# Performance work log

Hardware: AMD Instinct MI355X
Metric: run time of the kernel (lower is better)

## Reference

```python
"""One inference step of a 1-layer hybrid chunk-causal streaming encoder trunk.

Layer: x += W_o( sig(g_a) * W_ab(DiffAttn(h)) + sig(g_m) * W_mb(gMLP_SGU(h)) ),  h = RMSNorm(x)
       x += SwiGLU(RMSNorm(x))
One combined input projection w_in produces, per token: diff-attention q (H x 2 x DK),
k (H x 2 x DK), v (H x 2DK), gMLP u and v (GM_WIDTH each) and the two branch gates.
Differential attention uses per-head QK RMS-norm, a T5 relative-position bias table shared
by all layers, and the block-causal chunk mask (CHUNK = 64). The gMLP spatial gating unit
mixes positions inside 128-aligned chunks with a lower-triangular 128x128 matrix per
channel group.

Inputs:
  x_prompt (BATCH, SEQ, D_MODEL)            first SEQ frames of BATCH new streams
  x_sample (DEC_BATCH, DEC_SEQ, D_MODEL)    next DEC_SEQ frames of DEC_BATCH streams
  cache_k  (DEPTH, DEC_BATCH, PAST_LEN, N_HEADS, 2, DK)  QK-normed keys of both maps
  cache_v  (DEPTH, DEC_BATCH, PAST_LEN, N_HEADS, HEAD_DIM)
  weights (see setup_inputs)
Outputs (tuple):
  y_prompt      (BATCH, SEQ, D_MODEL)
  y_sample      (DEC_BATCH, DEC_SEQ, D_MODEL)
  new_k_prompt  (DEPTH, BATCH, SEQ, N_HEADS, 2, DK)
  new_v_prompt  (DEPTH, BATCH, SEQ, N_HEADS, HEAD_DIM)
  new_k_sample  (DEPTH, DEC_BATCH, DEC_SEQ, N_HEADS, 2, DK)
  new_v_sample  (DEPTH, DEC_BATCH, DEC_SEQ, N_HEADS, HEAD_DIM)
  new_gm_v_sample (DEPTH, DEC_BATCH, DEC_SEQ, GM_WIDTH)  normalised gMLP v rows of the
                  open 128-chunk started at PAST_LEN
"""
import math
import jax, jax.numpy as jnp
from jax import lax
import numpy as np

D_MODEL = 1024
BATCH = 16
SEQ = 2048
DEPTH = 1
DEC_BATCH = 32
DEC_SEQ = 64
PAST_LEN = 2048

CHUNK = 64
N_HEADS = 8
HEAD_DIM = D_MODEL // N_HEADS
DK = HEAD_DIM // 2
SCALE = DK ** -0.5
N_BUCKETS = 32
MAX_DIST = 128
Q_BLOCK = 128
GM_CHUNK = 128
GM_GROUPS = 8
GM_WIDTH = D_MODEL
GM_GROUP_DIM = GM_WIDTH // GM_GROUPS
D_FF = ((8 * D_MODEL // 3 + 255) // 256) * 256
Q_W = N_HEADS * 2 * DK
K_W = N_HEADS * 2 * DK
V_W = N_HEADS * HEAD_DIM
IN_SIZES = [Q_W, K_W, V_W, GM_WIDTH, GM_WIDTH, D_MODEL, D_MODEL]
IN_W = sum(IN_SIZES)
SPLITS = [int(s) for s in np.cumsum(IN_SIZES)[:-1]]
EPS = 1e-6
NEG = -1e30


def rms_norm(x, g):
    xf = x.astype(jnp.float32)
    y = xf * lax.rsqrt(jnp.mean(xf * xf, axis=-1, keepdims=True) + EPS)
    return (y * g.astype(jnp.float32)).astype(x.dtype)


def rel_bucket(rel):
    half = N_BUCKETS // 2
    max_exact = half // 2
    ret = jnp.where(rel > 0, half, 0)
    n = jnp.abs(rel)
    nf = jnp.maximum(n, 1).astype(jnp.float32)
    large = max_exact + (jnp.log(nf / max_exact) / math.log(MAX_DIST / max_exact)
                         * (half - max_exact)).astype(jnp.int32)
    large = jnp.minimum(large, half - 1)
    return ret + jnp.where(n < max_exact, n, large)


def rel_bias(table, q_pos, k_pos):
    bucket = rel_bucket(k_pos[None, :] - q_pos[:, None])
    return jnp.moveaxis(table[bucket].astype(jnp.float32), -1, 0)


def project_inputs(x, norm1_g, w_in, q_norm_g, k_norm_g, gm_norm_g):
    B, T, _ = x.shape
    h = rms_norm(x, norm1_g)
    q, k, v, gu, gv, ga, gg = jnp.split(h @ w_in, SPLITS, axis=-1)
    q = rms_norm(q.reshape(B, T, N_HEADS, 2, DK), q_norm_g)
    k = rms_norm(k.reshape(B, T, N_HEADS, 2, DK), k_norm_g)
    v = v.reshape(B, T, N_HEADS, HEAD_DIM)
    gu = jax.nn.gelu(gu)
    gv = rms_norm(jax.nn.gelu(gv), gm_norm_g)
    return q, k, v, gu, gv, ga, gg


def diff_lambda(lq1, lk1, lq2, lk2, lam_init):
    f = lambda a, b: jnp.exp(jnp.sum(a.astype(jnp.float32) * b.astype(jnp.float32)))
    return f(lq1, lk1) - f(lq2, lk2) + lam_init


def diff_attend(q, k, v, q_pos, k_pos, rel_table, lam, subln_g, lam_init):
    B, Tq = q.shape[:2]
    mask = (k_pos[None, :] // CHUNK) <= (q_pos[:, None] // CHUNK)
    bias = rel_bias(rel_table, q_pos, k_pos)
    s = jnp.einsum('bqhmd,bkhmd->bhmqk', q, k).astype(jnp.float32) * SCALE + bias[None, :, None]
    p = jax.nn.softmax(jnp.where(mask, s, NEG), axis=-1)
    a = p[:, :, 0] - lam * p[:, :, 1]
    o = jnp.einsum('bhqk,bkhd->bqhd', a.astype(v.dtype), v)
    o = rms_norm(o, subln_g) * (1.0 - lam_init)
    return o.reshape(B, Tq, N_HEADS * HEAD_DIM)


def prompt_attention(q, k, v, rel_table, lam, subln_g, lam_init):
    B, S = q.shape[:2]
    nb = S // Q_BLOCK
    qb = q.reshape(B, nb, Q_BLOCK, N_HEADS, 2, DK).swapaxes(0, 1)
    k_pos = jnp.arange(S)

    def one(args):
        q_blk, i = args
        q_pos = i * Q_BLOCK + jnp.arange(Q_BLOCK)
        return diff_attend(q_blk, k, v, q_pos, k_pos, rel_table, lam, subln_g, lam_init)

    o = lax.map(one, (qb, jnp.arange(nb)))
    return o.swapaxes(0, 1).reshape(B, S, V_W)


def gmlp_prompt(gu, gv, w_s, b):
    B, S, _ = gv.shape
    nc = S // GM_CHUNK
    vv = gv.reshape(B, nc, GM_CHUNK, GM_GROUPS, GM_GROUP_DIM)
    wm = (w_s * jnp.tril(jnp.ones((GM_CHUNK, GM_CHUNK), w_s.dtype))).astype(vv.dtype)
    z = jnp.einsum('gts,bnsgc->bntgc', wm, vv) + b.T[None, None, :, :, None].astype(vv.dtype)
    return gu * z.reshape(B, S, GM_WIDTH)


def gmlp_sample(gu, gv, w_s, b):
    B, T, _ = gv.shape
    wm = (w_s * jnp.tril(jnp.ones((GM_CHUNK, GM_CHUNK), w_s.dtype)))[:, :T, :T].astype(gv.dtype)
    z = jnp.einsum('gts,bsgc->btgc', wm, gv.reshape(B, T, GM_GROUPS, GM_GROUP_DIM))
    z = z + b[:, :T].T[None, :, :, None].astype(gv.dtype)
    return gu * z.reshape(B, T, GM_WIDTH)


def merge(attn, gm, ga, gg, w_ab, w_gb, w_out):
    y = jax.nn.sigmoid(ga) * (attn @ w_ab) + jax.nn.sigmoid(gg) * (gm @ w_gb)
    return y @ w_out


def swiglu_ffn(x, norm2_g, w_ffn_in, w_ffn_out):
    g, u = jnp.split(rms_norm(x, norm2_g) @ w_ffn_in, 2, axis=-1)
    return (jax.nn.silu(g) * u) @ w_ffn_out


def setup_inputs(seed: int = 0) -> dict:
    key = jax.random.key(seed)
    ks = jax.random.split(key, 24)
    nrm = lambda k, shape, s: jax.random.normal(k, shape, jnp.float32) * s
    gain = lambda k, shape: 1.0 + 0.02 * jax.random.normal(k, shape, jnp.float32)
    return {
        "x_prompt": nrm(ks[0], (BATCH, SEQ, D_MODEL), 1.0),
        "x_sample": nrm(ks[1], (DEC_BATCH, DEC_SEQ, D_MODEL), 1.0),
        "cache_k": nrm(ks[2], (DEPTH, DEC_BATCH, PAST_LEN, N_HEADS, 2, DK), 1.0),
        "cache_v": nrm(ks[3], (DEPTH, DEC_BATCH, PAST_LEN, N_HEADS, HEAD_DIM), 1.0),
        "rel_table": nrm(ks[4], (N_BUCKETS, N_HEADS), 0.5),
        "norm1_g": gain(ks[5], (DEPTH, D_MODEL)),
        "w_in": nrm(ks[6], (DEPTH, D_MODEL, IN_W), D_MODEL ** -0.5),
        "q_norm_g": gain(ks[7], (DEPTH, DK)),
        "k_norm_g": gain(ks[8], (DEPTH, DK)),
        "lambda_q1": nrm(ks[9], (DEPTH, DK), 0.1),
        "lambda_k1": nrm(ks[10], (DEPTH, DK), 0.1),
        "lambda_q2": nrm(ks[11], (DEPTH, DK), 0.1),
        "lambda_k2": nrm(ks[12], (DEPTH, DK), 0.1),
        "subln_g": gain(ks[13], (DEPTH, HEAD_DIM)),
        "gm_norm_g": gain(ks[14], (DEPTH, GM_WIDTH)),
        "gm_w_s": nrm(ks[15], (DEPTH, GM_GROUPS, GM_CHUNK, GM_CHUNK), GM_CHUNK ** -0.5),
        "gm_b": gain(ks[16], (DEPTH, GM_GROUPS, GM_CHUNK)),
        "w_attn_branch": nrm(ks[17], (DEPTH, V_W, D_MODEL), V_W ** -0.5),
        "w_gmlp_branch": nrm(ks[18], (DEPTH, GM_WIDTH, D_MODEL), GM_WIDTH ** -0.5),
        "w_out": nrm(ks[19], (DEPTH, D_MODEL, D_MODEL), D_MODEL ** -0.5),
        "norm2_g": gain(ks[20], (DEPTH, D_MODEL)),
        "w_ffn_in": nrm(ks[21], (DEPTH, D_MODEL, 2 * D_FF), D_MODEL ** -0.5),
        "w_ffn_out": nrm(ks[22], (DEPTH, D_FF, D_MODEL), D_FF ** -0.5),
    }


def reference(x_prompt, x_sample, cache_k, cache_v, rel_table, norm1_g, w_in, q_norm_g,
              k_norm_g, lambda_q1, lambda_k1, lambda_q2, lambda_k2, subln_g, gm_norm_g,
              gm_w_s, gm_b, w_attn_branch, w_gmlp_branch, w_out, norm2_g, w_ffn_in,
              w_ffn_out):
    xp, xs = x_prompt, x_sample
    past = cache_k.shape[2]
    T = xs.shape[1]
    kp_l, vp_l, ks_l, vs_l, gms_l = [], [], [], [], []
    for l in range(DEPTH):
        lam_init = 0.8 - 0.6 * math.exp(-0.3 * l)
        lam = diff_lambda(lambda_q1[l], lambda_k1[l], lambda_q2[l], lambda_k2[l], lam_init)

        q, k, v, gu, gv, ga, gg = project_inputs(xp, norm1_g[l], w_in[l], q_norm_g[l],
                                                 k_norm_g[l], gm_norm_g[l])
        att = prompt_attention(q, k, v, rel_table, lam, subln_g[l], lam_init)
        gm = gmlp_prompt(gu, gv, gm_w_s[l], gm_b[l])
        xp = xp + merge(att, gm, ga, gg, w_attn_branch[l], w_gmlp_branch[l], w_out[l])
        xp = xp + swiglu_ffn(xp, norm2_g[l], w_ffn_in[l], w_ffn_out[l])
        kp_l.append(k)
        vp_l.append(v)

        q, k, v, gu, gv, ga, gg = project_inputs(xs, norm1_g[l], w_in[l], q_norm_g[l],
                                                 k_norm_g[l], gm_norm_g[l])
        k_all = jnp.concatenate([cache_k[l].astype(k.dtype), k], axis=1)
        v_all = jnp.concatenate([cache_v[l].astype(v.dtype), v], axis=1)
        q_pos = past + jnp.arange(T)
        k_pos = jnp.arange(past + T)
        att = diff_attend(q, k_all, v_all, q_pos, k_pos, rel_table, lam, subln_g[l], lam_init)
        gm = gmlp_sample(gu, gv, gm_w_s[l], gm_b[l])
        xs = xs + merge(att, gm, ga, gg, w_attn_branch[l], w_gmlp_branch[l], w_out[l])
        xs = xs + swiglu_ffn(xs, norm2_g[l], w_ffn_in[l], w_ffn_out[l])
        ks_l.append(k)
        vs_l.append(v)
        gms_l.append(gv)

    new_k_prompt = jnp.stack(kp_l)
    new_v_prompt = jnp.stack(vp_l)
    new_k_sample = jnp.stack(ks_l)
    new_v_sample = jnp.stack(vs_l)
    new_gm_v_sample = jnp.stack(gms_l)
    return (xp, xs, new_k_prompt, new_v_prompt, new_k_sample, new_v_sample, new_gm_v_sample)
```

## Files before the change

kernel.hip:

```cpp
#include <hip/hip_runtime.h>
#include <hip/hip_cooperative_groups.h>
#include <cstdio>
#include <cstdint>
#include <type_traits>
namespace cg = cooperative_groups;
__device__ __forceinline__ int my_lane() { int l; asm volatile("v_mbcnt_lo_u32_b32 %0, -1, 0\n\tv_mbcnt_hi_u32_b32 %0, -1, %0" : "=v"(l)); return l; }
namespace pg8 {
#define PG8_LAS __attribute__((address_space(3)))
typedef unsigned short bf16_t;
typedef short bf16x8 __attribute__((ext_vector_type(8)));
typedef float f32x4 __attribute__((ext_vector_type(4)));
typedef float f32x2 __attribute__((ext_vector_type(2)));
typedef unsigned u32x4 __attribute__((ext_vector_type(4)));
typedef unsigned u32x2 __attribute__((ext_vector_type(2)));
constexpr int BM = 256, BK = 64, HALF = 128, HTB = HALF * BK * 2  , STAGE_BYTES = 8 * HTB, NXCD = 8, WGM = 8;

__host__ __device__ __forceinline__ int lds_byte(int r, int c) { const int st = (r >> 4) * 2 + (c >> 5), rr = r & 15, cc = c & 31, ob = rr * 64 + cc * 2; return st * 1024 + (ob ^ (((ob >> 9) & 1) << 5)); }
__host__ __device__ __forceinline__ void stage_rc(int b, int& R, int& C) { const int st = b / 1024, sb = b % 1024, swz = sb ^ (((sb >> 9) & 1) << 5); R = (st >> 1) * 16 + swz / 64; C = (st & 1) * 32 + (swz % 64) / 2; }
__host__ __device__ __forceinline__ int perm32(int rho) { const int n = rho >> 4, i = rho & 15; return 8 * (i >> 2) + 4 * n + (i & 3); }

struct Unit { int pm, pn; };
struct Gemm { const bf16_t* A; const bf16_t* Bt; int M, N, K; };

struct StaticOrder {
    int nM, nN, nwg, G, c;
    __host__ __device__ void init(int M, int N, int G_, int c_) { nM = M / BM; nN = N / BM; nwg = nM * nN; G = G_; c = c_; }
    __host__ __device__ bool next(int i, Unit& u) const {
        const long L = (long)i * G + c; if (L >= nwg) return false;
        int wgid = (int)L; { const int q = nwg / NXCD, r = nwg % NXCD, xcd = wgid % NXCD, off = wgid / NXCD; wgid = (xcd < r ? xcd * (q + 1) : r * (q + 1) + (xcd - r) * q) + off; }
        const int nig = WGM * nN, gid = wgid / nig, fm = gid * WGM, gsz = (nM - fm) < WGM ? (nM - fm) : WGM;
        u.pm = fm + ((wgid % nig) % gsz); u.pn = (wgid % nig) / gsz; return true;
    }
    __device__ __forceinline__ void a_ready(const Unit&) const {}
    __device__ __forceinline__ void done(const Unit&) const {}
};

__device__ __forceinline__ unsigned cvt_pk_bf16(float lo, float hi) { unsigned r; asm volatile("v_cvt_pk_bf16_f32 %0, %1, %2" : "=v"(r) : "v"(lo), "v"(hi)); return r; }
__device__ __forceinline__ float bf_lo(unsigned w) { return __uint_as_float(w << 16); }
__device__ __forceinline__ float bf_hi(unsigned w) { return __uint_as_float(w & 0xffff0000u); }

template <class Epi, class Sched, bool ALIGN_EPI = false, bool SP2 = false>
__device__ __forceinline__ void gemm_phase(PG8_LAS unsigned char* lds, const Gemm g, const Sched& S, const Epi& E, const int wid) {
    const int lane = my_lane(), tid = wid * 64 + lane, wr = wid >> 2, wc = wid & 3, fr = lane & 15, fq = lane >> 4;
    const int K = g.K, nt = K / BK;
    unsigned voffA[2], voffB[2];
#pragma unroll
    for (int i = 0; i < 2; ++i) { int R, C; stage_rc(tid * 16 + i * 8192, R, C); const int Rb = Epi::PERM ? ((R & ~31) + perm32(R & 31)) : R;
        voffA[i] = (unsigned)(R * K + C) * 2u; voffB[i] = (unsigned)(Rb * K + C) * 2u; }
    const size_t kstep = (size_t)(BK * 2);
    const size_t hstep = (size_t)HALF * K * 2;
    const size_t tstep = 2 * hstep;
    const unsigned ldsw = (unsigned)wid * 1024u;
    const int aoff = lds_byte(wr * 64 + fr, fq * 8), boff = lds_byte(wc * 32 + fr, fq * 8);
#define PG8_SA(b, h) (((b) * 2 + (h)) * HTB)
#define PG8_SB(b, h) ((4 + (b) * 2 + (h)) * HTB)
#define PG8_STAGE(bufoff, gbase, voff) do { _Pragma("unroll") for (int _i = 0; _i < 2; ++_i) \
        __builtin_amdgcn_global_load_lds((const unsigned*)((const char*)(gbase) + (voff)[_i]), (PG8_LAS unsigned*)(lds + (bufoff) + ldsw + _i * 8192), 16, 0, 0); } while (0)
#define PG8_LDA(dst, b, h) do { _Pragma("unroll") for (int m = 0; m < 4; ++m) _Pragma("unroll") for (int k = 0; k < 2; ++k) dst[m][k] = *(const PG8_LAS bf16x8*)(lds + PG8_SA(b, h) + aoff + m * 2048 + k * 1024); } while (0)
#define PG8_LDB(dst, b, h) do { _Pragma("unroll") for (int n = 0; n < 2; ++n) _Pragma("unroll") for (int k = 0; k < 2; ++k) dst[n][k] = *(const PG8_LAS bf16x8*)(lds + PG8_SB(b, h) + boff + n * 2048 + k * 1024); } while (0)
#define PG8_MMA(ai, bj, At, Bt) do { __builtin_amdgcn_s_setprio(1); _Pragma("unroll") for (int m = 0; m < 4; ++m) _Pragma("unroll") for (int n = 0; n < 2; ++n) _Pragma("unroll") for (int k = 0; k < 2; ++k) \
        acc[ai][bj][m][n] = __builtin_amdgcn_mfma_f32_16x16x32_bf16(Bt[n][k], At[m][k], acc[ai][bj][m][n], 0, 0, 0); __builtin_amdgcn_s_setprio(0); } while (0)
#define PG8_WAIT_V(n) asm volatile("s_waitcnt vmcnt(" #n ")" ::: "memory")
#define PG8_WAIT_L(n) asm volatile("s_waitcnt lgkmcnt(" #n ")" ::: "memory")
#define PG8_BAR __builtin_amdgcn_s_barrier()
#define PG8_SCHED __builtin_amdgcn_sched_barrier(0)
    Unit cur, nxt; int ui = 0;
    if (!S.next(0, cur)) return;
    f32x4 acc[2][2][4][2];
#pragma unroll
    for (int a = 0; a < 2; ++a)
#pragma unroll
        for (int b = 0; b < 2; ++b)
#pragma unroll
            for (int m = 0; m < 4; ++m)
#pragma unroll
                for (int n = 0; n < 2; ++n) acc[a][b][m][n] = (f32x4){0.f, 0.f, 0.f, 0.f};
    bf16x8 At[4][2], B0[2][2], B1[2][2];
    const char* cA = (const char*)g.A + (size_t)cur.pm * tstep; const char* cB = (const char*)g.Bt + (size_t)cur.pn * tstep;
    S.a_ready(cur);
    if constexpr (SP2) {
        PG8_STAGE(PG8_SB(0, 0), cB, voffB); PG8_STAGE(PG8_SB(0, 1), cB + hstep, voffB); PG8_STAGE(PG8_SA(0, 0), cA, voffA); PG8_STAGE(PG8_SA(0, 1), cA + hstep, voffA);
        if (wr == 1) PG8_BAR;
        PG8_WAIT_V(2); PG8_BAR;
        PG8_STAGE(PG8_SB(1, 0), cB + kstep, voffB); PG8_STAGE(PG8_SA(1, 0), cA + kstep, voffA); PG8_STAGE(PG8_SB(1, 1), cB + hstep + kstep, voffB);
        PG8_WAIT_V(6); PG8_BAR;
    } else {
        PG8_STAGE(PG8_SB(0, 0), cB, voffB); PG8_STAGE(PG8_SA(0, 0), cA, voffA); PG8_STAGE(PG8_SB(0, 1), cB + hstep, voffB); PG8_STAGE(PG8_SA(0, 1), cA + hstep, voffA);
        if (wr == 1) PG8_BAR;
        PG8_WAIT_V(4); PG8_BAR;
// ... 361 lines not shown
    bf16x8 b0 = *reinterpret_cast<const bf16x8*>(Ks + KSWZ(r32, cb));
    bf16x8 b1 = *reinterpret_cast<const bf16x8*>(Ks + KSWZ(32 + r32, cb));
    p0 = __builtin_amdgcn_mfma_f32_32x32x16_bf16(b0, qr[d0], p0, 0, 0, 0);
    p1 = __builtin_amdgcn_mfma_f32_32x32x16_bf16(b1, qr[d0], p1, 0, 0, 0); }
}
__device__ __forceinline__ int v_st(int k, int c) { const int kk = (k & ~0xC) | ((k & 4) << 1) | ((k & 8) >> 1); return ((kk >> 3) * 4 + (c >> 5)) * 512 + ((kk & 7) * 32 + (c & 31)) * 2; }
__device__ __forceinline__ int v_rd_base(int lane) { return ((lane & 3) << 3) | (((lane >> 2) & 3) << 6) | (((lane >> 4) & 1) << 5) | (((lane >> 5) & 1) << 8); }
constexpr int v_rd_off(int d0, int ks, int half) { return d0 * 512 + ks * 4096 + half * 2048; }
template <int OFF> __device__ __forceinline__ s16x4 tr_read(int vb) {
  s16x4 r; asm volatile("ds_read_b64_tr_b16 %0, %1 offset:%2" : "=&v"(r) : "v"(vb), "i"(OFF) : "memory"); return r;
}
template <int D0> __device__ __forceinline__ void pv_one(f32x16& od, int vb, bf16x8 pa0, bf16x8 pa1, bf16x8 pa2, bf16x8 pa3) {
  const s16x4 l0 = tr_read<v_rd_off(D0, 0, 0)>(vb), h0 = tr_read<v_rd_off(D0, 0, 1)>(vb), l1 = tr_read<v_rd_off(D0, 1, 0)>(vb), h1 = tr_read<v_rd_off(D0, 1, 1)>(vb);
  const s16x4 l2 = tr_read<v_rd_off(D0, 2, 0)>(vb), h2 = tr_read<v_rd_off(D0, 2, 1)>(vb), l3 = tr_read<v_rd_off(D0, 3, 0)>(vb), h3 = tr_read<v_rd_off(D0, 3, 1)>(vb);
  asm volatile("s_waitcnt lgkmcnt(0)" ::: "memory"); SBAR();
#define PK(L, H) (bf16x8){L[0], L[1], L[2], L[3], H[0], H[1], H[2], H[3]}
  od = __builtin_amdgcn_mfma_f32_32x32x16_bf16(pa0, PK(l0, h0), od, 0, 0, 0);
  od = __builtin_amdgcn_mfma_f32_32x32x16_bf16(pa1, PK(l1, h1), od, 0, 0, 0);
  od = __builtin_amdgcn_mfma_f32_32x32x16_bf16(pa2, PK(l2, h2), od, 0, 0, 0);
  od = __builtin_amdgcn_mfma_f32_32x32x16_bf16(pa3, PK(l3, h3), od, 0, 0, 0);
#undef PK
}
__device__ __forceinline__ void pv_d0(f32x16* o, int vb, bf16x8 pa0, bf16x8 pa1, bf16x8 pa2, bf16x8 pa3) {
  pv_one<0>(o[0], vb, pa0, pa1, pa2, pa3); pv_one<1>(o[1], vb, pa0, pa1, pa2, pa3); pv_one<2>(o[2], vb, pa0, pa1, pa2, pa3); pv_one<3>(o[3], vb, pa0, pa1, pa2, pa3);
}

struct AttnArgs {
  const bf16_t *qb, *kb, *vb;
  const float *cache_k, *cache_v;
  const float *newk, *newv;
  bf16_t* ag;
  const float* bias_tab;
  const float* lamp;
  const float* subln_g;
};

template <bool SAMPLE>
__device__ __forceinline__ void attn_unit(const AttnArgs& A, int b, int h, int qt, char* lds, const int wid) {
  using TK = typename std::conditional<SAMPLE, float, bf16_t>::type;
  using St = Stage<TK>;
  const int lane = my_lane(), tid = wid * 64 + lane, r32 = lane & 31, hi = lane >> 5;
  const int rg = wid >> 1, mp = wid & 1, rge = SAMPLE ? (rg & 1) : rg;
  const int NT = SAMPLE ? 34 : 2 * qt + 2;
  const int qpos0 = (SAMPLE ? PAST : qt * 128) + 32 * rge;
  const int rowq = (SAMPLE ? MP + b * DEC_SEQ : b * SEQ + qt * 128) + 32 * rge;
  const int vis_last = SAMPLE ? 32 : 2 * qt + (rg >> 1);
  bf16_t* V_lds = (bf16_t*)(lds + L_V); bf16_t* K_lds = (bf16_t*)(lds + L_K);
  float* ws = (float*)(lds + L_WS) + wid * 64; float* li_l = ws; float* al_l = ws + 32;
  float* bt = (float*)(lds + L_BT);
  if (tid < 192) bt[tid] = A.bias_tab[h * 192 + tid];
  float m_reg = NEGBIG, l_reg = 0; f32x16 o[4];
#pragma unroll
  for (int d = 0; d < 4; ++d)
#pragma unroll
    for (int r = 0; r < 16; ++r) o[d][r] = 0.f;
  bf16x8 qr[4];
  { const bf16_t* Qw = A.qb + (size_t)(rowq + r32) * 1024 + h * 128 + mp * 64 + hi * 8;
#pragma unroll
    for (int d0 = 0; d0 < 4; ++d0) qr[d0] = *reinterpret_cast<const bf16x8*>(Qw + d0 * 16); }
  const int sr = tid >> 4, sc = (tid & 15) * 8, vst0 = v_st(sr, sc), vst1 = v_st(32 + sr, sc);
  const int vb0 = (int)(uintptr_t)V_lds + v_rd_base(lane);
  const TK *kbase, *vbase;
  if constexpr (SAMPLE) { kbase = A.cache_k + (size_t)b * PAST * 1024 + h * 128; vbase = A.cache_v + (size_t)b * PAST * 1024 + h * 128; }
  else { kbase = (const TK*)A.kb + (size_t)b * SEQ * 1024 + h * 128; vbase = (const TK*)A.vb + (size_t)b * SEQ * 1024 + h * 128; }
  const float* nk = A.newk + (size_t)b * DEC_SEQ * 1024 + h * 128; const float* nv = A.newv + (size_t)b * DEC_SEQ * 1024 + h * 128;
  struct { typename St::T vs0, vs1, ks0, ks1; } sg;
#define KSRC(t) (SAMPLE ? (((t) < 32) ? (const TK*)(kbase + (size_t)(t) * KVBLK * 1024) : (const TK*)nk) : (const TK*)(kbase + (size_t)(t) * KVBLK * 1024))
#define VSRC(t) (SAMPLE ? (((t) < 32) ? (const TK*)(vbase + (size_t)(t) * KVBLK * 1024) : (const TK*)nv) : (const TK*)(vbase + (size_t)(t) * KVBLK * 1024))
#define SLOAD(t) do { const TK* kp_ = KSRC(t); const TK* vp_ = VSRC(t); \
    sg.vs0 = St::ld8(vp_ + (size_t)sr * 1024 + sc); sg.vs1 = St::ld8(vp_ + (size_t)(32 + sr) * 1024 + sc); \
    sg.ks0 = St::ld8(kp_ + (size_t)sr * 1024 + sc); sg.ks1 = St::ld8(kp_ + (size_t)(32 + sr) * 1024 + sc); } while (0)
#define SWRITE(bf) do { *(bf16x8*)((char*)V_lds + (bf) * SHM_V + vst0) = St::tobf(sg.vs0);          \
    *(bf16x8*)((char*)V_lds + (bf) * SHM_V + vst1) = St::tobf(sg.vs1); const int kc = sc * 2;               \
    *(bf16x8*)((char*)K_lds + (bf) * SHM_K + KSWZ(sr, kc)) = St::tobf(sg.ks0);                       \
    *(bf16x8*)((char*)K_lds + (bf) * SHM_K + KSWZ(32 + sr, kc)) = St::tobf(sg.ks1); } while (0)
#define RESC(a) do { if (__any((a) < 1.f)) { if (hi == 0) al_l[r32] = (a); asm volatile("s_waitcnt lgkmcnt(0)" ::: "memory"); \
    _Pragma("unroll") for (int d = 0; d < 4; ++d) _Pragma("unroll") for (int r = 0; r < 16; ++r) o[d][r] *= al_l[crow(r, hi)]; } } while (0)
#define T_MASKED(t) ((t) > vis_last)
#define T_FAR(t) (64 * (t) + 63 - qpos0 <= -91)
#define CINIT(t) ((!T_MASKED(t) && T_FAR(t)) ? bt0 : 0.f)
#define FIX(P0, P1, t) do { if (T_MASKED(t)) { _Pragma("unroll") for (int r = 0; r < 16; ++r) { P0[r] = NEGBIG; P1[r] = NEGBIG; } } \
    else if (!T_FAR(t)) { const int db_ = 64 * (t) - (qpos0 + r32) + 127; \
      _Pragma("unroll") for (int r = 0; r < 16; ++r) { const int i0_ = db_ + crow(r, hi); P0[r] += bt[i0_ < 0 ? 0 : i0_]; const int i1_ = i0_ + 32; P1[r] += bt[i1_ < 0 ? 0 : i1_]; } } } while (0)
  f32x16 pA0, pA1, pB0, pB1; float mnA, mnB, alA, alB; bf16x8 pa0, pa1, pa2, pa3;
  SLOAD(0); asm volatile("s_waitcnt vmcnt(0)" ::: "memory"); SWRITE(0); __syncthreads();
  const float bt0 = bt[0];
  qkt(pA0, pA1, (const char*)K_lds, qr, r32, hi, mp, CINIT(0)); FIX(pA0, pA1, 0); partialSM(pA0, pA1, m_reg, mnA, alA);
  SLOAD(1); asm volatile("s_waitcnt vmcnt(0)" ::: "memory"); SWRITE(1); __syncthreads();
  for (int j = 1; j + 1 < NT; j += 2) {
    SBAR(); qkt(pB0, pB1, (const char*)K_lds + SHM_K, qr, r32, hi, mp, CINIT(j)); FIX(pB0, pB1, j);
    finishSM(pA0, pA1, alA, l_reg, pa0, pa1, pa2, pa3); SBAR();
    SLOAD(j + 1); SBAR();
    pv_d0(o, vb0, pa0, pa1, pa2, pa3); partialSM(pB0, pB1, m_reg, mnB, alB);
    __syncthreads(); asm volatile("s_waitcnt vmcnt(0)" ::: "memory"); SWRITE(0);
    RESC(alB); __syncthreads();
    SBAR(); qkt(pA0, pA1, (const char*)K_lds, qr, r32, hi, mp, CINIT(j + 1)); FIX(pA0, pA1, j + 1);
    finishSM(pB0, pB1, alB, l_reg, pa0, pa1, pa2, pa3); SBAR();
    { const int tn = (j + 2 < NT) ? j + 2 : NT - 1; SLOAD(tn); } SBAR();
    pv_d0(o, vb0 + SHM_V, pa0, pa1, pa2, pa3); partialSM(pA0, pA1, m_reg, mnA, alA);
    __syncthreads(); asm volatile("s_waitcnt vmcnt(0)" ::: "memory"); SWRITE(1);
    RESC(alA); __syncthreads();
  }
  SBAR(); qkt(pB0, pB1, (const char*)K_lds + SHM_K, qr, r32, hi, mp, CINIT(NT - 1)); FIX(pB0, pB1, NT - 1);
  finishSM(pA0, pA1, alA, l_reg, pa0, pa1, pa2, pa3); SBAR();
  pv_d0(o, vb0, pa0, pa1, pa2, pa3); partialSM(pB0, pB1, m_reg, mnB, alB);
  __syncthreads(); RESC(alB);
  finishSM(pB0, pB1, alB, l_reg, pa0, pa1, pa2, pa3); SBAR();
  pv_d0(o, vb0 + SHM_V, pa0, pa1, pa2, pa3);
  if (hi == 0) li_l[r32] = l_reg; asm volatile("s_waitcnt lgkmcnt(0)" ::: "memory");
  const float lamv = mp ? A.lamp[0] : 1.f;
  float sc16[16];
#pragma unroll
  for (int r = 0; r < 16; ++r) sc16[r] = __builtin_amdgcn_rcpf(li_l[crow(r, hi)]) * lamv;
  __syncthreads();
  float* X = (float*)lds + rg * (32 * XS);
  if (mp == 1) {
#pragma unroll
    for (int r = 0; r < 16; ++r)
#pragma unroll
      for (int d0 = 0; d0 < 4; ++d0) X[crow(r, hi) * XS + d0 * 32 + r32] = o[d0][r] * sc16[r];
  }
  __syncthreads();
  if (mp == 0) {
#pragma unroll
    for (int r = 0; r < 16; ++r)
#pragma unroll
      for (int d0 = 0; d0 < 4; ++d0) { const int ix = crow(r, hi) * XS + d0 * 32 + r32; X[ix] = o[d0][r] * sc16[r] - X[ix]; }
    asm volatile("s_waitcnt lgkmcnt(0)" ::: "memory");
    const int row = lane >> 1, half = lane & 1;
    const f32x4* xr = (const f32x4*)(X + row * XS + 64 * half);
    f32x4 xv[16]; float ss = 0.f;
#pragma unroll
    for (int i = 0; i < 16; ++i) { xv[i] = xr[i]; ss += (xv[i][0] * xv[i][0] + xv[i][1] * xv[i][1]) + (xv[i][2] * xv[i][2] + xv[i][3] * xv[i][3]); }
    ss += __shfl_xor(ss, 1);
    const float rn = __builtin_amdgcn_rsqf(ss * (1.0f / 128.0f) + EPS) * (1.0f - LAM_INIT);
    if (!SAMPLE || rg < 2) {
      bf16_t* op = A.ag + (size_t)(rowq + row) * 2048 + h * 128 + 64 * half;
      const f32x4* gp = (const f32x4*)(A.subln_g + 64 * half);
#pragma unroll
      for (int i = 0; i < 8; ++i) { const f32x4 g0 = gp[2 * i], g1 = gp[2 * i + 1]; const f32x4 a0 = xv[2 * i] * g0 * rn, a1 = xv[2 * i + 1] * g1 * rn;
        u32x4 w = {cvtpk(a0[0], a0[1]), cvtpk(a0[2], a0[3]), cvtpk(a1[0], a1[1]), cvtpk(a1[2], a1[3])}; *(u32x4*)(op + 8 * i) = w; }
    }
  }
  __syncthreads();
#undef KSRC
#undef VSRC
#undef SLOAD
#undef SWRITE
#undef RESC
#undef T_MASKED
#undef T_FAR
#undef CINIT
#undef FIX
}

struct SguArgs {
  const bf16_t *gub, *gvb;
  const float* gvss;
  const bf16_t* wm;
  const float *gn, *gmb;
  bf16_t* ag;
  float* out;
};
constexpr int SG_WM = 0, SG_GT = 34816, SG_RS = 69632, SG_STR = 136;
__device__ __forceinline__ void sgu_item(const SguArgs& S, int row0, int g, bool samp, char* lds, const int wid) {
  const int lane = my_lane(), tid = wid * 64 + lane, r32 = lane & 31, hi = lane >> 5;
  const int T = samp ? 64 : 128;
  bf16_t* wmL = (bf16_t*)(lds + SG_WM); bf16_t* gvT = (bf16_t*)(lds + SG_GT); float* rsL = (float*)(lds + SG_RS);
  if (tid < 128) { float r = 0.f;
    if (tid < T) { const f32x4* sp = (const f32x4*)(S.gvss + (size_t)(row0 + tid) * 16); const f32x4 s0 = sp[0], s1 = sp[1], s2 = sp[2], s3 = sp[3];
      const float tot = ((s0[0] + s0[1]) + (s0[2] + s0[3])) + ((s1[0] + s1[1]) + (s1[2] + s1[3])) + ((s2[0] + s2[1]) + (s2[2] + s2[3])) + ((s3[0] + s3[1]) + (s3[2] + s3[3]));
      r = __builtin_amdgcn_rsqf(tot * (1.0f / 1024.0f) + EPS); }
    rsL[tid] = r; }
#pragma unroll
  for (int i = 0; i < 4; ++i) { const int ch = tid + 512 * i, rw = ch >> 4, c8 = (ch & 15) * 8;
    *(u32x4*)(wmL + rw * SG_STR + c8) = *(const u32x4*)(S.wm + (size_t)g * 16384 + rw * 128 + c8); }
  __syncthreads();
#pragma unroll 1
  for (int i = 0; i < 4; ++i) { const int ch = tid + 512 * i, s = ch >> 4, cc = (ch & 15) * 8;
    u32x4 x = {0u, 0u, 0u, 0u};
    if (s < T) x = *(const u32x4*)(S.gvb + (size_t)(row0 + s) * 1024 + g * 128 + cc);
    const float r = rsL[s];
    float f[8] = {__uint_as_float(x.x << 16) * r, __uint_as_float(x.x & 0xffff0000u) * r, __uint_as_float(x.y << 16) * r, __uint_as_float(x.y & 0xffff0000u) * r,
                  __uint_as_float(x.z << 16) * r, __uint_as_float(x.z & 0xffff0000u) * r, __uint_as_float(x.w << 16) * r, __uint_as_float(x.w & 0xffff0000u) * r};
#pragma unroll
    for (int j = 0; j < 8; j += 2) { const unsigned w = cvtpk(f[j], f[j + 1]); gvT[(cc + j) * SG_STR + s] = (bf16_t)(w & 0xffffu); gvT[(cc + j + 1) * SG_STR + s] = (bf16_t)(w >> 16); }
    if (samp && s < T) { const f32x4* gp = (const f32x4*)(S.gn + g * 128 + cc); const f32x4 g0 = gp[0], g1 = gp[1];
      float* op = S.out + O_GM + (size_t)(row0 - MP + s) * 1024 + g * 128 + cc;
      *(f32x4*)op = (f32x4){f[0] * g0[0], f[1] * g0[1], f[2] * g0[2], f[3] * g0[3]}; *(f32x4*)(op + 4) = (f32x4){f[4] * g1[0], f[5] * g1[1], f[6] * g1[2], f[7] * g1[3]}; }
  }
  __syncthreads();
  const int tb = wid >> 1, cbp = wid & 1;
  if (32 * tb < T) {
    f32x16 acc[2];
#pragma unroll
    for (int c = 0; c < 2; ++c)
#pragma unroll
      for (int r = 0; r < 16; ++r) acc[c][r] = 0.f;
    for (int ks = 0; ks <= 2 * tb + 1; ++ks) {
      const bf16x8 a = *(const bf16x8*)(wmL + (32 * tb + r32) * SG_STR + 16 * ks + 8 * hi);
#pragma unroll
      for (int c = 0; c < 2; ++c) { const bf16x8 bfr = *(const bf16x8*)(gvT + (32 * (2 * cbp + c) + r32) * SG_STR + 16 * ks + 8 * hi);
        acc[c] = __builtin_amdgcn_mfma_f32_32x32x16_bf16(a, bfr, acc[c], 0, 0, 0); }
    }
#pragma unroll
    for (int c = 0; c < 2; ++c) { const int col = g * 128 + 32 * (2 * cbp + c) + r32; const float gnc = S.gn[col];
#pragma unroll
      for (int r = 0; r < 16; ++r) { const int t = 32 * tb + crow(r, hi); const size_t grow = (size_t)(row0 + t);
        const float z = acc[c][r] * gnc + S.gmb[g * 128 + t];
        const float gu = __uint_as_float((unsigned)S.gub[grow * 1024 + col] << 16);
        const unsigned w = cvtpk(gu * z, 0.f); S.ag[grow * 2048 + 1024 + col] = (bf16_t)(w & 0xffffu); } }
  }
  __syncthreads();
}
#undef KSWZ
#undef SBAR
}
#define LAS __attribute__((address_space(3)))
typedef unsigned short bf16;
typedef unsigned v4u __attribute__((ext_vector_type(4)));
typedef float f32x4 __attribute__((ext_vector_type(4)));
constexpr int NWAVES = 8;
constexpr int LDS_BYTES = 131072;
constexpr size_t MiB = 1u << 20;
constexpr size_t SZ_ACT = (size_t)MT * 1024 * 2;
constexpr size_t WS_BT1 = 0;
constexpr size_t WS_BT3 = WS_BT1 + (size_t)IN_W * 1024 * 2;
constexpr size_t WS_BT4 = WS_BT3 + (size_t)1024 * 2048 * 2;
constexpr size_t WS_BT5 = WS_BT4 + (size_t)1024 * 1024 * 2;
constexpr size_t WS_BT6 = WS_BT5 + (size_t)2 * D_FF * 1024 * 2;
constexpr size_t WS_WM  = WS_BT6 + (size_t)1024 * D_FF * 2;
constexpr size_t WS_MISC = WS_WM + (size_t)8 * 128 * 128 * 2;
constexpr size_t WS_R1  = WS_MISC + 8192;
constexpr size_t WS_GVSS = WS_R1 + (size_t)MT * 4;
constexpr size_t WS_X1SS = WS_GVSS + (size_t)MT * 64;
constexpr size_t WS_XB  = ((WS_X1SS + (size_t)MT * 64 + 4095) / 4096) * 4096;
constexpr size_t WS_Q   = WS_XB + SZ_ACT;
constexpr size_t WS_K   = WS_Q + SZ_ACT, WS_V = WS_K + SZ_ACT, WS_GU = WS_V + SZ_ACT, WS_GV = WS_GU + SZ_ACT;
constexpr size_t WS_SGA = WS_GV + SZ_ACT, WS_SGG = WS_SGA + SZ_ACT;
constexpr size_t WS_AG  = WS_SGG + SZ_ACT;
constexpr size_t WS_X1F = WS_AG + 2 * SZ_ACT;
constexpr size_t WS_END = WS_X1F + 2 * SZ_ACT;
static_assert((size_t)MT * D_FF * 2 <= 5 * SZ_ACT, "act overlays q..gv");

struct Args {
    const float *x_prompt, *x_sample, *cache_k, *cache_v, *rel_table, *norm1_g, *w_in, *q_norm_g, *k_norm_g, *lq1, *lk1, *lq2, *lk2, *subln_g, *gm_norm_g, *gm_w_s, *gm_b,
                *w_ab, *w_gb, *w_out, *norm2_g, *w_ffn_in, *w_ffn_out;
    float* out; unsigned char* ws; int ph_lo, ph_hi;
};

__device__ __forceinline__ unsigned f2bf(float f) { unsigned u = __builtin_bit_cast(unsigned, f); return (u + 0x7fffu + ((u >> 16) & 1u)) >> 16; }
__device__ __forceinline__ unsigned pk2(float lo, float hi) { return f2bf(lo) | (f2bf(hi) << 16); }
__device__ __forceinline__ float wave_sum(float v) {
#pragma unroll
    for (int o = 1; o < 64; o <<= 1) v += __shfl_xor(v, o);
    return v;
}
__device__ __forceinline__ void p0_transpose_item(const float* W, int N, int k0, int n0, bf16* WT, int ldt, int orow0, int koff, const float* scale, LAS float* scr, int lane) {
#pragma unroll 8
    for (int i = 0; i < 32; ++i) { const int kk = 2 * i + (lane >> 5); const float s = scale ? scale[k0 + kk] : 1.f; scr[kk * 33 + (lane & 31)] = W[(size_t)(k0 + kk) * N + n0 + (lane & 31)] * s; }
    asm volatile("s_waitcnt lgkmcnt(0)" ::: "memory");
    const int c = lane & 7;
#pragma unroll
    for (int j = 0; j < 4; ++j) { const int n = (lane >> 3) + 8 * j; const LAS float* s = scr + (8 * c) * 33 + n;
        v4u o; o.x = pk2(s[0 * 33], s[1 * 33]); o.y = pk2(s[2 * 33], s[3 * 33]); o.z = pk2(s[4 * 33], s[5 * 33]); o.w = pk2(s[6 * 33], s[7 * 33]);
        *(v4u*)(WT + (size_t)(orow0 + n) * ldt + koff + k0 + 8 * c) = o; }
    asm volatile("s_waitcnt lgkmcnt(0)" ::: "memory");
}
__device__ __forceinline__ int rel_bucket(int rel) {
    const int n = rel < 0 ? -rel : rel; int bk;
    if (n < 8) bk = n; else if (n < 12) bk = 8; else if (n < 16) bk = 9; else if (n < 23) bk = 10; else if (n < 32) bk = 11; else if (n < 46) bk = 12; else if (n < 64) bk = 13; else if (n < 91) bk = 14; else bk = 15;
    return (rel > 0 ? 16 : 0) + bk;
}

__device__ __forceinline__ void p0_prologue(const Args& a, LAS unsigned char* lds, int vcu, int G, const int wave) {
    unsigned char* ws = a.ws;
    const int lane = my_lane(), tid = wave * 64 + lane, gw = vcu * NWAVES + wave, NGW = G * NWAVES;
    LAS float* scr = (LAS float*)(lds + wave * 16384);
    constexpr int I1 = 16 * (IN_W / 32), I3 = 16 * 32, I5 = 16 * (2 * D_FF / 32), I6 = (D_FF / 64) * 32;
    constexpr int NITEMS = I1 + 3 * I3 + I5 + I6;
    for (int it = gw; it < NITEMS; it += NGW) {
        int r = it;
        if (r < I1) { const int nb = IN_W / 32, kb = r / nb, n0 = (r % nb) * 32, tile = n0 >> 8, L = n0 & 255, P = 128 * ((L >> 5) & 1) + 32 * (L >> 6);
            p0_transpose_item(a.w_in, IN_W, 64 * kb, n0, (bf16*)(ws + WS_BT1), 1024, tile * 256 + P, 0, a.norm1_g, scr, lane); continue; } r -= I1;
        if (r < I3) { const int kb = r / 32, n0 = (r % 32) * 32; p0_transpose_item(a.w_ab, 1024, 64 * kb, n0, (bf16*)(ws + WS_BT3), 2048, n0, 0, nullptr, scr, lane); continue; } r -= I3;
        if (r < I3) { const int kb = r / 32, n0 = (r % 32) * 32; p0_transpose_item(a.w_gb, 1024, 64 * kb, n0, (bf16*)(ws + WS_BT3), 2048, n0, 1024, nullptr, scr, lane); continue; } r -= I3;
        if (r < I3) { const int kb = r / 32, n0 = (r % 32) * 32; p0_transpose_item(a.w_out, 1024, 64 * kb, n0, (bf16*)(ws + WS_BT4), 1024, n0, 0, nullptr, scr, lane); continue; } r -= I3;
        if (r < I5) { const int nb = 2 * D_FF / 32, kb = r / nb, n0 = (r % nb) * 32, half = n0 >= D_FF ? 1 : 0, jh = n0 - half * D_FF, orow = (jh >> 7) * 256 + 128 * half + (jh & 127);
            p0_transpose_item(a.w_ffn_in, 2 * D_FF, 64 * kb, n0, (bf16*)(ws + WS_BT5), 1024, orow, 0, a.norm2_g, scr, lane); continue; } r -= I5;
        { const int kb = r / 32, n0 = (r % 32) * 32; p0_transpose_item(a.w_ffn_out, 1024, 64 * kb, n0, (bf16*)(ws + WS_BT6), D_FF, n0, 0, nullptr, scr, lane); }
    }
    for (int i = gw * 64 + lane; i < 8 * 128 * 128 / 4; i += NGW * 64) { const int e = i * 4, t = (e >> 7) & 127, s = e & 127; const f32x4 w = *(const f32x4*)(a.gm_w_s + e);
        const unsigned lo = pk2(s <= t ? w[0] : 0.f, s + 1 <= t ? w[1] : 0.f), hi = pk2(s + 2 <= t ? w[2] : 0.f, s + 3 <= t ? w[3] : 0.f);
        *(unsigned long long*)((bf16*)(ws + WS_WM) + e) = (unsigned long long)lo | ((unsigned long long)hi << 32); }
    for (int m = gw; m < MT; m += NGW) {
        const float* xrow = (m < MP) ? a.x_prompt + (size_t)m * 1024 : a.x_sample + (size_t)(m - MP) * 1024;
        const f32x4* xr = (const f32x4*)xrow + lane; f32x4 v[4]; float s = 0.f;
#pragma unroll
        for (int j = 0; j < 4; ++j) { v[j] = xr[64 * j]; s += (v[j][0] * v[j][0] + v[j][1] * v[j][1]) + (v[j][2] * v[j][2] + v[j][3] * v[j][3]); }
        s = wave_sum(s);
        if (lane == 0) ((float*)(ws + WS_R1))[m] = __builtin_amdgcn_rsqf(s * (1.0f / 1024.0f) + EPS);
        unsigned long long* o8 = (unsigned long long*)((bf16*)(ws + WS_XB) + (size_t)m * 1024) + lane;
#pragma unroll
        for (int j = 0; j < 4; ++j) o8[64 * j] = (unsigned long long)pk2(v[j][0], v[j][1]) | ((unsigned long long)pk2(v[j][2], v[j][3]) << 32);
    }
    if (blockIdx.x == 0) {
        float* misc = (float*)(ws + WS_MISC);
        for (int i = tid; i < 8 * 192; i += NWAVES * 64) { const int h = i / 192, idx = i % 192, rel = idx - 127;
            misc[i] = (idx < 191) ? a.rel_table[rel_bucket(rel) * 8 + h] * LOG2E : 0.f; }
        if (wave == 0) { const float s1 = wave_sum(a.lq1[lane] * a.lk1[lane]), s2 = wave_sum(a.lq2[lane] * a.lk2[lane]);
            if (lane == 0) misc[8 * 192] = __expf(s1) - __expf(s2) + LAM_INIT; }
    }
}

__global__ void __launch_bounds__(NWAVES * 64, 2) fwd_megakernel(Args args) {
    extern __shared__ __attribute__((aligned(16))) unsigned char lds[];
    cg::grid_group grid = cg::this_grid();
    LAS unsigned char* ldsl = (LAS unsigned char*)lds;
    const int wave = __builtin_amdgcn_readfirstlane(threadIdx.x >> 6);
    const int G = gridDim.x, bx = blockIdx.x, vcu = (G % 8 == 0) ? (bx % 8) * (G / 8) + bx / 8 : bx;
    unsigned char* ws = args.ws;
    const int lo = args.ph_lo, hi = args.ph_hi;
#define IN(k) (lo <= (k) && (k) < hi)
#define SEAM(k) do { if (IN(k) && IN((k) + 1)) grid.sync(); } while (0)
    if (IN(0)) { p0_prologue(args, ldsl, vcu, G, wave); __syncthreads(); }
    SEAM(0);
    if (IN(1)) {
        pg8::Gemm g{(const bf16*)(ws + WS_XB), (const bf16*)(ws + WS_BT1), MT, IN_W, 1024}; pg8::StaticOrder S; S.init(MT, IN_W, G, bx);
        pg8::EpiInProj E{(const float*)(ws + WS_R1), (bf16*)(ws + WS_Q),
                         args.out, (float*)(ws + WS_GVSS), args.q_norm_g, args.k_norm_g};
        pg8::gemm_phase<pg8::EpiInProj, pg8::StaticOrder, true, true>(ldsl, g, S, E, wave);
    }
    SEAM(1);
    if (IN(2)) {
        const float* misc = (const float*)(ws + WS_MISC);
        att::AttnArgs A{(const bf16*)(ws + WS_Q), (const bf16*)(ws + WS_K), (const bf16*)(ws + WS_V), args.cache_k, args.cache_v, args.out + O_KS, args.out + O_VS,
                        (bf16*)(ws + WS_AG), misc, misc + 8 * 192, args.subln_g};
        for (int u = vcu; u < DEC_BATCH * NH; u += G) att::attn_unit<true>(A, u >> 3, u & 7, 0, (char*)lds, wave);
        for (int w = vcu; w < BATCH * NH * 2; w += G) { const int bh = w >> 1, s0 = 4 * (w & 1);
            for (int i = 0; i < 4; ++i) { att::attn_unit<false>(A, bh >> 3, bh & 7, s0 + i, (char*)lds, wave); att::attn_unit<false>(A, bh >> 3, bh & 7, 15 - (s0 + i), (char*)lds, wave); } }
        att::SguArgs SG{(const bf16*)(ws + WS_GU), (const bf16*)(ws + WS_GV), (const float*)(ws + WS_GVSS), (const bf16*)(ws + WS_WM), args.gm_norm_g, args.gm_b, (bf16*)(ws + WS_AG), args.out};
        for (int it = vcu; it < (MP / 128) * 8 + DEC_BATCH * 8; it += G) {
            if (it < (MP / 128) * 8) att::sgu_item(SG, (it >> 3) * 128, it & 7, false, (char*)lds, wave);
            else { const int r = it - (MP / 128) * 8; att::sgu_item(SG, MP + (r >> 3) * 64, r & 7, true, (char*)lds, wave); }
        }
    }
    SEAM(2);
    if (IN(3)) {
        pg8::Gemm g{(const bf16*)(ws + WS_AG), (const bf16*)(ws + WS_BT3), MT, 1024, 2048}; pg8::StaticOrder S; S.init(MT, 1024, G, bx);
        pg8::EpiMerge E{(const bf16*)(ws + WS_SGA), (const bf16*)(ws + WS_SGG), (bf16*)(ws + WS_XB)};
        pg8::gemm_phase<pg8::EpiMerge, pg8::StaticOrder, true, true>(ldsl, g, S, E, wave);
    }
    SEAM(3);
    if (IN(4)) {
        pg8::Gemm g{(const bf16*)(ws + WS_XB), (const bf16*)(ws + WS_BT4), MT, 1024, 1024}; pg8::StaticOrder S; S.init(MT, 1024, G, bx);
        pg8::EpiOutRes E{args.x_prompt, args.x_sample, (float*)(ws + WS_X1F), (bf16*)(ws + WS_AG), (float*)(ws + WS_X1SS)};
        pg8::gemm_phase<pg8::EpiOutRes, pg8::StaticOrder, true, true>(ldsl, g, S, E, wave);
    }
    SEAM(4);
    if (IN(5)) {
        pg8::Gemm g{(const bf16*)(ws + WS_AG), (const bf16*)(ws + WS_BT5), MT, 2 * D_FF, 1024}; pg8::StaticOrder S; S.init(MT, 2 * D_FF, G, bx);
        pg8::EpiSwiGLU E{(const float*)(ws + WS_X1SS), (bf16*)(ws + WS_Q)};
        pg8::gemm_phase<pg8::EpiSwiGLU, pg8::StaticOrder, true, true>(ldsl, g, S, E, wave);
    }
    SEAM(5);
    if (IN(6)) {
        pg8::Gemm g{(const bf16*)(ws + WS_Q), (const bf16*)(ws + WS_BT6), MT, 1024, D_FF}; pg8::StaticOrder S; S.init(MT, 1024, G, bx);
        pg8::EpiFinal E{(const float*)(ws + WS_X1F), args.out};
        pg8::gemm_phase<pg8::EpiFinal, pg8::StaticOrder, true, true>(ldsl, g, S, E, wave);
    }
#undef IN
#undef SEAM
}

#ifndef MK_N_LAUNCHES
#define MK_N_LAUNCHES 1
#endif
extern "C" void kernel_launch(void* const* d_in, const int* in_sizes, int n_in, void* d_out, int out_size, void* d_ws, size_t ws_size, hipStream_t stream) {
    static int grid = 0;
    if (grid == 0) {
        if (n_in != 23 || (size_t)out_size != O_END || ws_size < WS_END) { fprintf(stderr, "kernel_launch: unexpected shapes: n_in %d out %d ws %zu (need %zu)\n", n_in, out_size, ws_size, (size_t)WS_END); grid = -1; return; }
        int dev = 0, cus = 0, per_cu = 0;
        if (hipGetDevice(&dev) != hipSuccess || hipDeviceGetAttribute(&cus, hipDeviceAttributeMultiprocessorCount, dev) != hipSuccess) { grid = -1; return; }
        if (hipFuncSetAttribute((const void*)fwd_megakernel, hipFuncAttributeMaxDynamicSharedMemorySize, LDS_BYTES) != hipSuccess) { fprintf(stderr, "kernel_launch: hipFuncSetAttribute failed\n"); grid = -1; return; }
        if (hipOccupancyMaxActiveBlocksPerMultiprocessor(&per_cu, (const void*)fwd_megakernel, NWAVES * 64, LDS_BYTES) != hipSuccess || per_cu < 1) { fprintf(stderr, "kernel_launch: occupancy query says %d\n", per_cu); grid = -1; return; }
        grid = cus;
    }
    if (grid < 0) return;
    Args a{};
    const float** p = (const float**)&a;
    for (int i = 0; i < 23; ++i) p[i] = (const float*)d_in[i];
    a.out = (float*)d_out; a.ws = (unsigned char*)d_ws;
#if MK_N_LAUNCHES == 1
    a.ph_lo = 0; a.ph_hi = 7;
    void* kargs[] = {&a};
    hipError_t e = hipLaunchCooperativeKernel((const void*)fwd_megakernel, dim3(grid), dim3(NWAVES * 64), kargs, LDS_BYTES, stream);
    if (e != hipSuccess) fprintf(stderr, "cooperative launch failed: %s (grid %d)\n", hipGetErrorString(e), grid);
#else
    for (int ph = 0; ph < 7; ++ph) { a.ph_lo = ph; a.ph_hi = ph + 1;
        void* kargs[] = {&a};
        hipError_t e = hipLaunchCooperativeKernel((const void*)fwd_megakernel, dim3(grid), dim3(NWAVES * 64), kargs, LDS_BYTES, stream);
        if (e != hipSuccess) { fprintf(stderr, "launch %d failed: %s (grid %d)\n", ph, hipGetErrorString(e), grid); break; } }
#endif
}
```

Measured before the change: 2.342 ms.

## Replace grid.sync with hierarchical per-XCD atomic barrier and skip idle sample-attention waves

Adds a two-level barrier for the megakernel's phase seams: blocks first gather on a per-XCD counter, then one representative per XCD meets on a global counter. The first seam still uses grid.sync, and there the XCD population is learned. This is meant to cut the cross-die atomic traffic and latency of cooperative grid.sync. The control words need a hipMemsetAsync before every launch, and the spin loops carry a timeout escape. Separately, in sample-mode attention, the row groups beyond the first two skip their QK/softmax/PV math while still joining the barriers, removing wasted work for the short decode queries.

```diff
diff --git a/kernel.hip b/kernel.hip
--- a/kernel.hip
+++ b/kernel.hip
@@ -5,6 +5,75 @@
 #include <type_traits>
 namespace cg = cooperative_groups;
 __device__ __forceinline__ int my_lane() { int l; asm volatile("v_mbcnt_lo_u32_b32 %0, -1, 0\n\tv_mbcnt_hi_u32_b32 %0, -1, %0" : "=v"(l)); return l; }
+#define LAS __attribute__((address_space(3)))
+#define XB_TMO      128
+#define XB_XCNT(j)  (256  + 64 * (j))
+#define XB_XSUB(j)  (1280 + 64 * (j))
+#define XB_XGEN(j)  (2304 + 64 * (j))
+#define XB_TOP      3328
+#define XB_TOPGEN   3392
+#define XCD_BAR_WORDS 3456
+#define XB_SPIN_CAP (1u << 18)
+
+__device__ __forceinline__ unsigned xb_ld(unsigned* p)              { return __hip_atomic_load(p, __ATOMIC_RELAXED, __HIP_MEMORY_SCOPE_AGENT); }
+__device__ __forceinline__ unsigned xb_add(unsigned* p, unsigned v) { return __hip_atomic_fetch_add(p, v, __ATOMIC_RELAXED, __HIP_MEMORY_SCOPE_AGENT); }
+__device__ __forceinline__ unsigned xb_xcc_id() { return (unsigned)__builtin_amdgcn_s_getreg((3 << 11) | 20) & 0xFu; }
+#define XB_SPIN(cond, bar) do { unsigned _sp = 0; while (cond) { __builtin_amdgcn_s_sleep(1); \
+    if ((++_sp & 255u) == 0u) { if (xb_ld(&(bar)[XB_TMO])) break; if (_sp > XB_SPIN_CAP) { atomicAdd(&(bar)[XB_TMO], 1u); break; } } } } while (0)
+
+struct XcdBarrier {
+    unsigned* bar; unsigned x;
+    volatile LAS unsigned* st;
+};
+
+__device__ __forceinline__ XcdBarrier xcd_barrier_post(unsigned* bar, volatile LAS unsigned* st) {
+    XcdBarrier b; b.bar = bar; b.x = xb_xcc_id(); b.st = st;
+    if (threadIdx.x == 0) (void)xb_add(&bar[XB_XCNT(b.x)], 1u);
+    return b;
+}
+__device__ __forceinline__ void xcd_barrier_complete(unsigned* bar, unsigned x, unsigned& nloc, unsigned& nx) {
+    const unsigned G = gridDim.x * gridDim.y * gridDim.z;
+    unsigned sum, cnt, mine, sp = 0u;
+    for (;;) {
+        sum = 0u; cnt = 0u; mine = 0u;
+#pragma unroll
+        for (unsigned j = 0; j < 16; ++j) { const unsigned c = xb_ld(&bar[XB_XCNT(j)]); sum += c; cnt += (c > 0u) ? 1u : 0u; mine = (j == x) ? c : mine; }
+        if (sum == G) break;
+        __builtin_amdgcn_s_sleep(1);
+        if ((++sp & 255u) == 0u) { if (xb_ld(&bar[XB_TMO])) break; if (sp > XB_SPIN_CAP) { atomicAdd(&bar[XB_TMO], 1u); break; } }
+    }
+    nloc = mine > 0u ? mine : 1u; nx = cnt > 0u ? cnt : 1u;
+}
+
+__device__ __forceinline__ void xcd_barrier(const XcdBarrier& b) {
+    asm volatile("s_waitcnt vmcnt(0)" ::: "memory");
+    __syncthreads();
+    if (threadIdx.x == 0) {
+        unsigned* bar = b.bar;
+        __builtin_amdgcn_s_waitcnt(0);
+        unsigned nloc = b.st[0], nx = b.st[1];
+        if (nloc == 0u) { xcd_barrier_complete(bar, b.x, nloc, nx); b.st[0] = nloc; b.st[1] = nx; }
+        const unsigned old = xb_add(&bar[XB_XSUB(b.x)], 1u);
+        const unsigned gen = old / nloc;
+        if (old + 1u == (gen + 1u) * nloc) {
+            __builtin_amdgcn_fence(__ATOMIC_RELEASE, "agent");
+            asm volatile("s_waitcnt vmcnt(0)" ::: "memory");
+            const unsigned og = xb_add(&bar[XB_TOP], 1u);
+            const unsigned tg = og / nx;
+            if (og + 1u == (tg + 1u) * nx) xb_add(&bar[XB_TOPGEN], 1u);
+            else XB_SPIN(xb_ld(&bar[XB_TOPGEN]) == tg, bar);
+            __builtin_amdgcn_fence(__ATOMIC_ACQUIRE, "agent");
+            xb_add(&bar[XB_XGEN(b.x)], 1u);
+            asm volatile("s_waitcnt vmcnt(0)" ::: "memory");
+        } else {
+            XB_SPIN(xb_ld(&bar[XB_XGEN(b.x)]) == gen, bar);
+            __builtin_amdgcn_fence(__ATOMIC_ACQUIRE, "agent");
+            asm volatile("s_waitcnt vmcnt(0)" ::: "memory");
+        }
+    }
+    __syncthreads();
+}
+
 namespace pg8 {
 #define PG8_LAS __attribute__((address_space(3)))
 typedef unsigned short bf16_t;
@@ -532,31 +601,33 @@
 #define FIX(P0, P1, t) do { if (T_MASKED(t)) { _Pragma("unroll") for (int r = 0; r < 16; ++r) { P0[r] = NEGBIG; P1[r] = NEGBIG; } } \
     else if (!T_FAR(t)) { const int db_ = 64 * (t) - (qpos0 + r32) + 127; \
       _Pragma("unroll") for (int r = 0; r < 16; ++r) { const int i0_ = db_ + crow(r, hi); P0[r] += bt[i0_ < 0 ? 0 : i0_]; const int i1_ = i0_ + 32; P1[r] += bt[i1_ < 0 ? 0 : i1_]; } } } while (0)
-  f32x16 pA0, pA1, pB0, pB1; float mnA, mnB, alA, alB; bf16x8 pa0, pa1, pa2, pa3;
+  f32x16 pA0, pA1, pB0, pB1; float mnA = 0.f, mnB = 0.f, alA = 1.f, alB = 1.f; bf16x8 pa0, pa1, pa2, pa3;
+  const bool act = !SAMPLE || rg < 2;
   SLOAD(0); asm volatile("s_waitcnt vmcnt(0)" ::: "memory"); SWRITE(0); __syncthreads();
   const float bt0 = bt[0];
-  qkt(pA0, pA1, (const char*)K_lds, qr, r32, hi, mp, CINIT(0)); FIX(pA0, pA1, 0); partialSM(pA0, pA1, m_reg, mnA, alA);
+  if (act) { qkt(pA0, pA1, (const char*)K_lds, qr, r32, hi, mp, CINIT(0)); FIX(pA0, pA1, 0); partialSM(pA0, pA1, m_reg, mnA, alA); }
   SLOAD(1); asm volatile("s_waitcnt vmcnt(0)" ::: "memory"); SWRITE(1); __syncthreads();
   for (int j = 1; j + 1 < NT; j += 2) {
-    SBAR(); qkt(pB0, pB1, (const char*)K_lds + SHM_K, qr, r32, hi, mp, CINIT(j)); FIX(pB0, pB1, j);
-    finishSM(pA0, pA1, alA, l_reg, pa0, pa1, pa2, pa3); SBAR();
+    SBAR(); if (act) { qkt(pB0, pB1, (const char*)K_lds + SHM_K, qr, r32, hi, mp, CINIT(j)); FIX(pB0, pB1, j);
+    finishSM(pA0, pA1, alA, l_reg, pa0, pa1, pa2, pa3); } SBAR();
     SLOAD(j + 1); SBAR();
-    pv_d0(o, vb0, pa0, pa1, pa2, pa3); partialSM(pB0, pB1, m_reg, mnB, alB);
+    if (act) { pv_d0(o, vb0, pa0, pa1, pa2, pa3); partialSM(pB0, pB1, m_reg, mnB, alB); }
     __syncthreads(); asm volatile("s_waitcnt vmcnt(0)" ::: "memory"); SWRITE(0);
-    RESC(alB); __syncthreads();
-    SBAR(); qkt(pA0, pA1, (const char*)K_lds, qr, r32, hi, mp, CINIT(j + 1)); FIX(pA0, pA1, j + 1);
-    finishSM(pB0, pB1, alB, l_reg, pa0, pa1, pa2, pa3); SBAR();
+    if (act) RESC(alB); __syncthreads();
+    SBAR(); if (act) { qkt(pA0, pA1, (const char*)K_lds, qr, r32, hi, mp, CINIT(j + 1)); FIX(pA0, pA1, j + 1);
+    finishSM(pB0, pB1, alB, l_reg, pa0, pa1, pa2, pa3); } SBAR();
     { const int tn = (j + 2 < NT) ? j + 2 : NT - 1; SLOAD(tn); } SBAR();
-    pv_d0(o, vb0 + SHM_V, pa0, pa1, pa2, pa3); partialSM(pA0, pA1, m_reg, mnA, alA);
+    if (act) { pv_d0(o, vb0 + SHM_V, pa0, pa1, pa2, pa3); partialSM(pA0, pA1, m_reg, mnA, alA); }
     __syncthreads(); asm volatile("s_waitcnt vmcnt(0)" ::: "memory"); SWRITE(1);
-    RESC(alA); __syncthreads();
+    if (act) RESC(alA); __syncthreads();
   }
-  SBAR(); qkt(pB0, pB1, (const char*)K_lds + SHM_K, qr, r32, hi, mp, CINIT(NT - 1)); FIX(pB0, pB1, NT - 1);
+  SBAR(); if (act) { qkt(pB0, pB1, (const char*)K_lds + SHM_K, qr, r32, hi, mp, CINIT(NT - 1)); FIX(pB0, pB1, NT - 1);
   finishSM(pA0, pA1, alA, l_reg, pa0, pa1, pa2, pa3); SBAR();
-  pv_d0(o, vb0, pa0, pa1, pa2, pa3); partialSM(pB0, pB1, m_reg, mnB, alB);
-  __syncthreads(); RESC(alB);
+  pv_d0(o, vb0, pa0, pa1, pa2, pa3); partialSM(pB0, pB1, m_reg, mnB, alB); }
+  __syncthreads();
+  if (act) { RESC(alB);
   finishSM(pB0, pB1, alB, l_reg, pa0, pa1, pa2, pa3); SBAR();
-  pv_d0(o, vb0 + SHM_V, pa0, pa1, pa2, pa3);
+  pv_d0(o, vb0 + SHM_V, pa0, pa1, pa2, pa3); }
   if (hi == 0) li_l[r32] = l_reg; asm volatile("s_waitcnt lgkmcnt(0)" ::: "memory");
   const float lamv = mp ? A.lamp[0] : 1.f;
   float sc16[16];
@@ -666,15 +737,16 @@
 #undef KSWZ
 #undef SBAR
 }
-#define LAS __attribute__((address_space(3)))
 typedef unsigned short bf16;
 typedef unsigned v4u __attribute__((ext_vector_type(4)));
 typedef float f32x4 __attribute__((ext_vector_type(4)));
 constexpr int NWAVES = 8;
-constexpr int LDS_BYTES = 131072;
+constexpr int LDS_BYTES = 131072 + 64;
+constexpr int LDS_MISC = 131072;
+constexpr size_t WS_CTL = 0, CTL_BYTES = 16384;
 constexpr size_t MiB = 1u << 20;
 constexpr size_t SZ_ACT = (size_t)MT * 1024 * 2;
-constexpr size_t WS_BT1 = 0;
+constexpr size_t WS_BT1 = CTL_BYTES;
 constexpr size_t WS_BT3 = WS_BT1 + (size_t)IN_W * 1024 * 2;
 constexpr size_t WS_BT4 = WS_BT3 + (size_t)1024 * 2048 * 2;
 constexpr size_t WS_BT5 = WS_BT4 + (size_t)1024 * 1024 * 2;
@@ -771,8 +843,11 @@
     const int G = gridDim.x, bx = blockIdx.x, vcu = (G % 8 == 0) ? (bx % 8) * (G / 8) + bx / 8 : bx;
     unsigned char* ws = args.ws;
     const int lo = args.ph_lo, hi = args.ph_hi;
+    if (threadIdx.x < 16) ((LAS unsigned*)(ldsl + LDS_MISC))[threadIdx.x] = 0u;
+    __syncthreads();
+    XcdBarrier bar = xcd_barrier_post((unsigned*)(ws + WS_CTL), (volatile LAS unsigned*)(ldsl + LDS_MISC));
 #define IN(k) (lo <= (k) && (k) < hi)
-#define SEAM(k) do { if (IN(k) && IN((k) + 1)) grid.sync(); } while (0)
+#define SEAM(k) do { if (IN(k) && IN((k) + 1)) { if ((k) == 0) { asm volatile("s_waitcnt vmcnt(0)" ::: "memory"); __syncthreads(); grid.sync(); } else xcd_barrier(bar); } } while (0)
     if (IN(0)) { p0_prologue(args, ldsl, vcu, G, wave); __syncthreads(); }
     SEAM(0);
     if (IN(1)) {
@@ -837,6 +912,7 @@
         grid = cus;
     }
     if (grid < 0) return;
+    if (hipMemsetAsync((char*)d_ws + WS_CTL, 0, CTL_BYTES, stream) != hipSuccess) { fprintf(stderr, "kernel_launch: memset failed\n"); return; }
     Args a{};
     const float** p = (const float**)&a;
     for (int i = 0; i < 23; ++i) p[i] = (const float*)d_in[i];
```

After: 2.270 ms. -3.1%, faster.
